# Performance work log

Hardware: AMD Instinct MI355X
Metric: run time of the kernel (lower is better)

## Reference

```python
import math
import jax, jax.numpy as jnp
from jax import lax
import numpy as np

D_MODEL = 1024
BATCH = 32
SEQ = 2048
DEPTH = 4
DEC_BATCH = 8
DEC_SEQ = 32
PAST_LEN = 1024

CHUNK = 64
Q_BLOCK = 128
D_MIX = D_MODEL
DA_HEADS = 4
DA_WIDTH = D_MIX // 2
DA_DV = DA_WIDTH // DA_HEADS
DA_DK = DA_DV // 2
ROT_DIM = DA_DK // 4
ROPE_THETA = 500000.0
GM_WIDTH = D_MIX - DA_WIDTH
GM_GROUPS = 4
GM_CH = GM_WIDTH // GM_GROUPS
GM_CHUNK = 128
MEM_LEN = 256
X_HEADS = 4
X_DH = D_MODEL // X_HEADS
D_FF = 2816
CONV_W = 3
EPS = 1e-6
DA_QK_COLS = DA_HEADS * 2 * DA_DK
IN_COLS = 2 * DA_QK_COLS + DA_WIDTH + 2 * GM_WIDTH
NEG = float(np.finfo(np.float32).min)


def rmsnorm(x, g):
    xf = x.astype(jnp.float32)
    y = xf * lax.rsqrt(jnp.mean(xf * xf, axis=-1, keepdims=True) + EPS)
    return (y * g.astype(jnp.float32)).astype(x.dtype)


def partial_rope(x, pos):
    half = ROT_DIM // 2
    inv = ROPE_THETA ** (-jnp.arange(half, dtype=jnp.float32) / half)
    ang = pos.astype(jnp.float32)[:, None] * inv[None, :]
    cos = jnp.cos(ang)[:, None, None, :]
    sin = jnp.sin(ang)[:, None, None, :]
    x1 = x[..., :half].astype(jnp.float32)
    x2 = x[..., half:ROT_DIM].astype(jnp.float32)
    rot = jnp.concatenate([x1 * cos - x2 * sin, x2 * cos + x1 * sin], axis=-1)
    return jnp.concatenate([rot.astype(x.dtype), x[..., ROT_DIM:]], axis=-1)


def diff_attn_block(q, k, v, q_pos, k_pos, lam):
    s = jnp.einsum('bqhmd,bkhmd->bhmqk', q, k,
                   preferred_element_type=jnp.float32) * (DA_DK ** -0.5)
    mask = (k_pos[None, :] // CHUNK) <= (q_pos[:, None] // CHUNK)
    s = jnp.where(mask, s, NEG)
    p = jax.nn.softmax(s, axis=-1)
    a = p[:, :, 0] - lam * p[:, :, 1]
    return jnp.einsum('bhqk,bkhd->bqhd', a.astype(v.dtype), v)


def diff_attention(q, k, v, q_pos, k_pos, lam):
    B, Sq = q.shape[0], q.shape[1]
    if Sq > Q_BLOCK and Sq % Q_BLOCK == 0:
        nb = Sq // Q_BLOCK
        qb = q.reshape(B, nb, Q_BLOCK, DA_HEADS, 2, DA_DK).transpose(1, 0, 2, 3, 4, 5)
        pb = q_pos.reshape(nb, Q_BLOCK)
        out = lax.map(lambda a: diff_attn_block(a[0], k, v, a[1], k_pos, lam), (qb, pb))
        return out.transpose(1, 0, 2, 3, 4).reshape(B, Sq, DA_HEADS, DA_DV)
    return diff_attn_block(q, k, v, q_pos, k_pos, lam)


def spatial_gate(u, gv, w_s, b_s):
    B, S = u.shape[0], u.shape[1]
    L = min(S, GM_CHUNK)
    n = S // L
    tri = jnp.tril(jnp.ones((L, L), dtype=bool))
    w = jnp.where(tri[None], w_s[:, :L, :L], 0.0)
    vc = gv.reshape(B, n, L, GM_GROUPS, GM_CH)
    s = jnp.einsum('gts,bnsgc->bntgc', w, vc) + b_s[:, :L].T[None, None, :, :, None]
    return u * s.reshape(B, S, GM_WIDTH)


def mem_kv(mem, norm_g, wk, wv, kg):
    B, M, _ = mem.shape
    m = rmsnorm(mem, norm_g)
    k = rmsnorm((m @ wk).reshape(B, M, X_HEADS, X_DH), kg)
    v = (m @ wv).reshape(B, M, X_HEADS, X_DH)
    return k, v


def cross_attend(h, mk, mv, wq, wo, qg):
    B, S, _ = h.shape
    q = rmsnorm((h @ wq).reshape(B, S, X_HEADS, X_DH), qg)
    s = jnp.einsum('bqhd,bkhd->bhqk', q, mk,
                   preferred_element_type=jnp.float32) * (X_DH ** -0.5)
    p = jax.nn.softmax(s, axis=-1)
    o = jnp.einsum('bhqk,bkhd->bqhd', p.astype(mv.dtype), mv).reshape(B, S, D_MODEL)
    return o @ wo


def conv_ffn(h, hist, w_up, conv_w, conv_b, w_down):
    S = h.shape[1]
    g, up = jnp.split(h @ w_up, 2, axis=-1)
    gp = jnp.concatenate([hist, g], axis=1)
    c = conv_b + sum(conv_w[j] * gp[:, j:j + S] for j in range(CONV_W))
    a = jax.nn.silu(c) * up
    return a @ w_down, gp[:, -(CONV_W - 1):]


def trunk_layer(x, pos, past_k, past_v, mem_k, mem_v, conv_hist, w, lam_init):
    B, S, _ = x.shape
    h = rmsnorm(x, w['norm_mix_g'])
    z = h @ w['w_in']
    c1 = DA_QK_COLS
    c2 = 2 * DA_QK_COLS
    c3 = c2 + DA_WIDTH
    c4 = c3 + GM_WIDTH
    q, k, v, u, gv = jnp.split(z, [c1, c2, c3, c4], axis=-1)
    q = partial_rope(rmsnorm(q.reshape(B, S, DA_HEADS, 2, DA_DK), w['da_q_norm_g']), pos)
    k = partial_rope(rmsnorm(k.reshape(B, S, DA_HEADS, 2, DA_DK), w['da_k_norm_g']), pos)
    v = v.reshape(B, S, DA_HEADS, DA_DV)
    if past_k is None:
        k_all, v_all, k_pos = k, v, pos
    else:
        k_all = jnp.concatenate([past_k, k], axis=1)
        v_all = jnp.concatenate([past_v, v], axis=1)
        k_pos = jnp.arange(past_k.shape[1] + S)
    f32 = jnp.float32
    lam = (jnp.exp(jnp.sum(w['lambda_q1'].astype(f32) * w['lambda_k1'].astype(f32)))
           - jnp.exp(jnp.sum(w['lambda_q2'].astype(f32) * w['lambda_k2'].astype(f32)))
           + lam_init)
    o = diff_attention(q, k_all, v_all, pos, k_pos, lam)
    o = (rmsnorm(o, w['da_subln_g']) * (1.0 - lam_init)).reshape(B, S, DA_WIDTH)
    u = jax.nn.gelu(u)
    gv = rmsnorm(jax.nn.gelu(gv).reshape(B, S, GM_GROUPS, GM_CH), w['gm_norm_g'])
    g_out = spatial_gate(u, gv, w['gm_w_s'], w['gm_b'])
    x = x + jnp.concatenate([o, g_out], axis=-1) @ w['w_out']
    x = x + cross_attend(rmsnorm(x, w['norm_x_g']), mem_k, mem_v,
                         w['wq_c'], w['wo_c'], w['xq_norm_g'])
    f, conv_state = conv_ffn(rmsnorm(x, w['norm_ffn_g']), conv_hist,
                             w['w_up'], w['conv_w'], w['conv_b'], w['w_down'])
    return x + f, k, v, gv, conv_state


def setup_inputs(seed: int = 0) -> dict:
    key = jax.random.key(seed)
    ks = iter(jax.random.split(key, 40))
    f32 = jnp.float32

    def nrm(shape, scale):
        return scale * jax.random.normal(next(ks), shape, f32)

    def gain(shape):
        return 1.0 + 0.05 * jax.random.normal(next(ks), shape, f32)

    return {
        'x_prompt': nrm((BATCH, SEQ, D_MODEL), 1.0),
        'x_sample': nrm((DEC_BATCH, DEC_SEQ, D_MODEL), 1.0),
        'cache_da_k': nrm((DEPTH, DEC_BATCH, PAST_LEN, DA_HEADS, 2, DA_DK), 1.0),
        'cache_da_v': nrm((DEPTH, DEC_BATCH, PAST_LEN, DA_HEADS, DA_DV), 1.0),
        'cache_mem_k': nrm((DEPTH, DEC_BATCH, MEM_LEN, X_HEADS, X_DH), 1.0),
        'cache_mem_v': nrm((DEPTH, DEC_BATCH, MEM_LEN, X_HEADS, X_DH), 1.0),
        'state_ffn_conv': nrm((DEPTH, DEC_BATCH, CONV_W - 1, D_FF), 1.0),
        'mem_prompt': nrm((BATCH, MEM_LEN, D_MODEL), 1.0),
        'norm_mix_g': gain((DEPTH, D_MODEL)),
        'w_in': nrm((DEPTH, D_MODEL, IN_COLS), D_MODEL ** -0.5),
        'da_q_norm_g': gain((DEPTH, DA_DK)),
        'da_k_norm_g': gain((DEPTH, DA_DK)),
        'lambda_q1': nrm((DEPTH, DA_DK), 0.1),
        'lambda_k1': nrm((DEPTH, DA_DK), 0.1),
        'lambda_q2': nrm((DEPTH, DA_DK), 0.1),
        'lambda_k2': nrm((DEPTH, DA_DK), 0.1),
        'da_subln_g': gain((DEPTH, DA_DV)),
        'gm_norm_g': gain((DEPTH, GM_CH)),
        'gm_w_s': nrm((DEPTH, GM_GROUPS, GM_CHUNK, GM_CHUNK), GM_CHUNK ** -0.5),
        'gm_b': nrm((DEPTH, GM_GROUPS, GM_CHUNK), 0.02),
        'w_out': nrm((DEPTH, D_MIX, D_MODEL), D_MIX ** -0.5),
        'norm_x_g': gain((DEPTH, D_MODEL)),
        'norm_mem_g': gain((DEPTH, D_MODEL)),
        'wq_c': nrm((DEPTH, D_MODEL, D_MODEL), D_MODEL ** -0.5),
        'wk_c': nrm((DEPTH, D_MODEL, D_MODEL), D_MODEL ** -0.5),
        'wv_c': nrm((DEPTH, D_MODEL, D_MODEL), D_MODEL ** -0.5),
        'wo_c': nrm((DEPTH, D_MODEL, D_MODEL), D_MODEL ** -0.5),
        'xq_norm_g': gain((DEPTH, X_DH)),
        'xk_norm_g': gain((DEPTH, X_DH)),
        'norm_ffn_g': gain((DEPTH, D_MODEL)),
        'w_up': nrm((DEPTH, D_MODEL, 2 * D_FF), D_MODEL ** -0.5),
        'conv_w': nrm((DEPTH, CONV_W, D_FF), CONV_W ** -0.5),
        'conv_b': nrm((DEPTH, D_FF), 0.02),
        'w_down': nrm((DEPTH, D_FF, D_MODEL), D_FF ** -0.5),
    }


def reference(x_prompt, x_sample, cache_da_k, cache_da_v, cache_mem_k, cache_mem_v,
              state_ffn_conv, mem_prompt, norm_mix_g, w_in, da_q_norm_g, da_k_norm_g,
              lambda_q1, lambda_k1, lambda_q2, lambda_k2, da_subln_g, gm_norm_g,
              gm_w_s, gm_b, w_out, norm_x_g, norm_mem_g, wq_c, wk_c, wv_c, wo_c,
              xq_norm_g, xk_norm_g, norm_ffn_g, w_up, conv_w, conv_b, w_down):
    S_p = x_prompt.shape[1]
    S_s = x_sample.shape[1]
    past = cache_da_k.shape[2]
    pos_p = jnp.arange(S_p)
    pos_s = past + jnp.arange(S_s)
    hist_p = jnp.zeros((x_prompt.shape[0], CONV_W - 1, D_FF), x_prompt.dtype)

    xp, xs = x_prompt, x_sample
    dk_p, dv_p, mk_p, mv_p, fc_p = [], [], [], [], []
    dk_s, dv_s, gv_s, fc_s = [], [], [], []
    for l in range(DEPTH):
        lam_init = 0.8 - 0.6 * math.exp(-0.3 * l)
        w = dict(norm_mix_g=norm_mix_g[l], w_in=w_in[l], da_q_norm_g=da_q_norm_g[l],
                 da_k_norm_g=da_k_norm_g[l], lambda_q1=lambda_q1[l], lambda_k1=lambda_k1[l],
                 lambda_q2=lambda_q2[l], lambda_k2=lambda_k2[l], da_subln_g=da_subln_g[l],
                 gm_norm_g=gm_norm_g[l], gm_w_s=gm_w_s[l], gm_b=gm_b[l], w_out=w_out[l],
                 norm_x_g=norm_x_g[l], wq_c=wq_c[l], wo_c=wo_c[l], xq_norm_g=xq_norm_g[l],
                 norm_ffn_g=norm_ffn_g[l], w_up=w_up[l], conv_w=conv_w[l],
                 conv_b=conv_b[l], w_down=w_down[l])
        mk, mv = mem_kv(mem_prompt, norm_mem_g[l], wk_c[l], wv_c[l], xk_norm_g[l])
        xp, k_new, v_new, _, conv_new = trunk_layer(
            xp, pos_p, None, None, mk, mv, hist_p, w, lam_init)
        dk_p.append(k_new); dv_p.append(v_new); mk_p.append(mk); mv_p.append(mv)
        fc_p.append(conv_new)
        xs, k_new, v_new, gv_new, conv_new = trunk_layer(
            xs, pos_s, cache_da_k[l], cache_da_v[l], cache_mem_k[l], cache_mem_v[l],
            state_ffn_conv[l], w, lam_init)
        dk_s.append(k_new); dv_s.append(v_new); gv_s.append(gv_new); fc_s.append(conv_new)

    return (xp, xs, jnp.stack(dk_p), jnp.stack(dv_p), jnp.stack(mk_p), jnp.stack(mv_p),
            jnp.stack(fc_p), jnp.stack(dk_s), jnp.stack(dv_s), jnp.stack(gv_s),
            jnp.stack(fc_s))
```

## Files before the change

### kernel.hip

```cpp
#include <hip/hip_runtime.h>
#include <hip/hip_cooperative_groups.h>
#include <cstdio>
#include <cstdint>
namespace cg = cooperative_groups;

#define LAS __attribute__((address_space(3)))
#define DI __device__ __forceinline__
typedef unsigned short bf16_t;
typedef short bf16x8 __attribute__((ext_vector_type(8)));
typedef float f32x4 __attribute__((ext_vector_type(4)));
typedef float f32x2 __attribute__((ext_vector_type(2)));
typedef float f32x16 __attribute__((ext_vector_type(16)));
typedef unsigned u32x4 __attribute__((ext_vector_type(4)));
typedef unsigned u32x2 __attribute__((ext_vector_type(2)));
typedef __bf16 bf16x2_t __attribute__((ext_vector_type(2)));

constexpr int DM = 1024, SEQ = 2048, NBATCH = 32, DEPTH = 4, RP = NBATCH * SEQ, DB = 8, DSEQ = 32, RS = DB * DSEQ, R = RP + RS;
constexpr int PAST = 1024, INC = 2560, DFF = 2816, UPC = 2 * DFF, MEMR = NBATCH * 256, NWAVES = 8, NTHR = 512;
constexpr float EPS = 1e-6f, LOG2E = 1.4426950408889634f;
constexpr float QSCALE = 0.125f * LOG2E;
constexpr float XSCALE = 0.0625f * LOG2E;

constexpr size_t O_Y = 0;
constexpr size_t O_DKP = (size_t)R * DM;
// ... 187 lines not shown
#undef PG8_WAIT_V
#undef PG8_WAIT_L
#undef PG8_BAR
#undef PG8_SCHED
}

#define EPI_ROWS_BEGIN _Pragma("unroll") for (int ai = 0; ai < 2; ++ai) _Pragma("unroll") for (int m = 0; m < 4; ++m) { const int row = u.pm * BM + ai * HALF + wr * 64 + m * 16 + fr;
#define EPI_ROWS_END }


DI void store_pair_transposed(bf16_t* Tcol0, int pitch, int r, int fr, unsigned w01, unsigned w23, unsigned w45, unsigned w67) {
    const bool odd = fr & 1;
    const unsigned s0 = odd ? w01 : w45, s1 = odd ? w23 : w67;
    const unsigned r0 = __shfl_xor(s0, 1), r1 = __shfl_xor(s1, 1);
    const unsigned X0 = odd ? r0 : w01, X1 = odd ? r1 : w23, Y0 = odd ? w45 : r0, Y1 = odd ? w67 : r1;
    bf16_t* base = Tcol0 + (size_t)(odd ? 4 : 0) * pitch + (r & ~1);
    *(unsigned*)(base) = (X0 & 0xffffu) | (Y0 << 16);
    *(unsigned*)(base + pitch) = (X0 >> 16) | (Y0 & 0xffff0000u);
    *(unsigned*)(base + 2 * (size_t)pitch) = (X1 & 0xffffu) | (Y1 << 16);
    *(unsigned*)(base + 3 * (size_t)pitch) = (X1 >> 16) | (Y1 & 0xffff0000u);
}
struct EpiIn {
    static constexpr bool PERM = true;
    bf16_t* Z; const acc_t* ssq; float* dvp; float* dvs; bf16_t* VT;
    DI void operator()(const f32x4 (&acc)[2][2][4][2], const Unit& u, int wr, int wc, int fr, int fq) const {
        const int colb = u.pn * BM + wc * 32 + 8 * fq;
        EPI_ROWS_BEGIN
            const float rs = rstd_of(acc_get(ssq + row, 1.0f / SSQ_SCALE), 1.0f / DM);
#pragma unroll
            for (int bj = 0; bj < 2; ++bj) { const int col = colb + bj * HALF; f32x4 v0 = acc[ai][bj][m][0] * rs, v1 = acc[ai][bj][m][1] * rs;
                if (u.pn == 4 || u.pn == 5) { float* dst = (row < RP ? dvp + (size_t)row * 512 : dvs + (size_t)(row - RP) * 512) + (col - 1024); *(f32x4*)dst = v0; *(f32x4*)(dst + 4) = v1;
                    if (u.pm < RP / BM) store_pair_transposed(VT + ((size_t)(row >> 11) * 512 + (col - 1024)) * SEQ, SEQ, row & (SEQ - 1), fr, pk2(v0[0], v0[1]), pk2(v0[2], v0[3]), pk2(v1[0], v1[1]), pk2(v1[2], v1[3])); }
                else { if (u.pn >= 6) {
#pragma unroll
                        for (int j = 0; j < 4; ++j) { v0[j] = gelu_t(v0[j]); v1[j] = gelu_t(v1[j]); } }
                    u32x4 w; w.x = pk2(v0[0], v0[1]); w.y = pk2(v0[2], v0[3]); w.z = pk2(v1[0], v1[1]); w.w = pk2(v1[2], v1[3]);
                    *(u32x4*)(Z + (size_t)row * INC + col) = w; } }
        EPI_ROWS_END
    }
};
struct EpiKV {
    static constexpr bool PERM = true;
    bf16_t* MK; const float* ssq; float* mvp; bf16_t* MVT;
    DI void operator()(const f32x4 (&acc)[2][2][4][2], const Unit& u, int wr, int wc, int fr, int fq) const {
        const int colb = (u.pn & 3) * BM + wc * 32 + 8 * fq;
        EPI_ROWS_BEGIN
            const float rs = rstd_of(ssq[row], 1.0f / DM);
#pragma unroll
            for (int bj = 0; bj < 2; ++bj) { const int col = colb + bj * HALF; const f32x4 v0 = acc[ai][bj][m][0] * rs, v1 = acc[ai][bj][m][1] * rs;
                if (u.pn >= 4) { float* dst = mvp + (size_t)row * DM + col; *(f32x4*)dst = v0; *(f32x4*)(dst + 4) = v1;
                    store_pair_transposed(MVT + ((size_t)(row >> 8) * DM + col) * 256, 256, row & 255, fr, pk2(v0[0], v0[1]), pk2(v0[2], v0[3]), pk2(v1[0], v1[1]), pk2(v1[2], v1[3])); }
                else { u32x4 w; w.x = pk2(v0[0], v0[1]); w.y = pk2(v0[2], v0[3]); w.z = pk2(v1[0], v1[1]); w.w = pk2(v1[2], v1[3]); *(u32x4*)(MK + (size_t)row * DM + col) = w; } }
        EPI_ROWS_END
    }
};
struct EpiRes {
    static constexpr bool PERM = true;
    float* Y; bf16_t* XB; acc_t* ssq_next;
    DI void operator()(const f32x4 (&acc)[2][2][4][2], const Unit& u, int wr, int wc, int fr, int fq) const {
        const int colb = u.pn * BM + wc * 32 + 8 * fq;
        EPI_ROWS_BEGIN
            float ss = 0.f;
#pragma unroll
// ... 149 lines not shown
    const float* xp = p->in[0]; const float* xs = p->in[1];
    for (int row0 = gw; row0 < R; row0 += 4 * ngw) {
        f32x4 v[4][4];
#pragma unroll
        for (int i = 0; i < 4; ++i) { const int row = row0 + i * ngw; if (row < R) { const float* src = row < RP ? xp + (size_t)row * DM : xs + (size_t)(row - RP) * DM;
#pragma unroll
            for (int j = 0; j < 4; ++j) v[i][j] = *(const f32x4*)(src + 4 * lane + 256 * j); } }
#pragma unroll
        for (int i = 0; i < 4; ++i) { const int row = row0 + i * ngw; if (row < R) { float ss = 0.f;
#pragma unroll
            for (int j = 0; j < 4; ++j) { const f32x4 x = v[i][j]; u32x2 w; w.x = pk2(x[0], x[1]); w.y = pk2(x[2], x[3]); *(u32x2*)(XB + (size_t)row * DM + 4 * lane + 256 * j) = w;
                ss += (x[0] * x[0] + x[1] * x[1]) + (x[2] * x[2] + x[3] * x[3]); }
            ss = wave_sum(ss); if (lane == 0) ssq[row] = (acc_t)(ss * SSQ_SCALE); } }
    }
    float* ssqm = (float*)(p->ws + WS_SSQM); bf16_t* MB = (bf16_t*)(p->ws + WS_MB);
    for (int row = gw; row < MEMR; row += ngw) {
        const float* src = p->in[7] + (size_t)row * DM; float ss = 0.f;
#pragma unroll
        for (int j = 0; j < 4; ++j) { const f32x4 v = *(const f32x4*)(src + 4 * lane + 256 * j);
            u32x2 w; w.x = pk2(v[0], v[1]); w.y = pk2(v[2], v[3]); *(u32x2*)(MB + (size_t)row * DM + 4 * lane + 256 * j) = w;
            ss += (v[0] * v[0] + v[1] * v[1]) + (v[2] * v[2] + v[3] * v[3]); }
        ss = wave_sum(ss); if (lane == 0) ssqm[row] = ss;
    }
    for (int i = R + gw * 64 + lane; i < DEPTH * 3 * R; i += ngw * 64) ssq[i] = 0ull;
}

DI void qk_post_row(bf16_t* Z, int row, const u32x4 w0, const u32x4 w1, const float* qg, const float* kg, float* dkp, float* dks, int lane) {
    bf16_t* ptr = Z + (size_t)row * INC + lane * 16;
    float a[8], b[8]; unpack8(w0, a); unpack8(w1, b);
    float ss = 0.f;
#pragma unroll
    for (int i = 0; i < 8; ++i) ss += a[i] * a[i] + b[i] * b[i];
    ss += __shfl_xor(ss, 1); ss += __shfl_xor(ss, 2);
    const float rs = rstd_of(ss, 1.0f / 64.f);
    const bool isq = lane < 32;
    const float* g = (isq ? qg : kg) + (lane & 3) * 16;
#pragma unroll
    for (int i = 0; i < 8; ++i) { a[i] *= rs * g[i]; b[i] *= rs * g[8 + i]; }
    const int pos = row < RP ? (row & (SEQ - 1)) : PAST + ((row - RP) & (DSEQ - 1));
    if ((lane & 3) == 0) {
        const float fp = (float)pos;
        const float hi[8] = {1.5905761719e-01f, 3.0853271484e-02f, 5.9814453125e-03f, 1.1606216431e-03f, 2.2506713867e-04f, 4.3630599976e-05f, 8.4638595581e-06f, 1.6409903765e-06f};
        const float lo[8] = {9.7325901152e-05f, 1.0491919966e-05f, 3.7404001887e-06f, 4.1998173828e-08f, 1.1940367806e-08f, 1.7352817849e-08f, 4.7125015001e-10f, 4.3588632703e-10f};
#pragma unroll
        for (int i = 0; i < 8; ++i) {
            float t = fp * hi[i]; t = t - rintf(t); t += fp * lo[i];
// ... 96 lines not shown
#pragma unroll
        for (int rg = 0; rg < 4; ++rg) { const int c0 = (2 * cp + cc) * 32 + 8 * rg + 4 * hi;
            const u32x2 uv = uw[cc][rg];
            u32x2 o; o.x = pk2(bflo(uv.x) * (acc[cc][4 * rg] + bias), bfhi(uv.x) * (acc[cc][4 * rg + 1] + bias)); o.y = pk2(bflo(uv.y) * (acc[cc][4 * rg + 2] + bias), bfhi(uv.y) * (acc[cc][4 * rg + 3] + bias));
            *(u32x2*)(H + (size_t)row * DM + 512 + g * 128 + c0) = o; }
    __syncthreads();
}
DI void gate_sample_unit(int un, const bf16_t* Z, bf16_t* H, const float* Wsl, const float* gmb, const float* gmg, float* gvs, LAS unsigned char* lds, int tid, int wid, int lane) {
    const int b = un >> 2, g = un & 3, row0 = RP + b * DSEQ;
    LAS float* gvn = (LAS float*)lds;
    for (int s = wid; s < DSEQ; s += NWAVES) {
        const unsigned w = *(const unsigned*)(Z + (size_t)(row0 + s) * INC + 2048 + g * 128 + 2 * lane);
        const float v0 = bflo(w), v1 = bfhi(w); const float ss = wave_sum(v0 * v0 + v1 * v1); const float rs = rstd_of(ss, 1.0f / 128.f);
        const float n0 = v0 * rs * gmg[2 * lane], n1 = v1 * rs * gmg[2 * lane + 1];
        gvn[s * 128 + 2 * lane] = n0; gvn[s * 128 + 2 * lane + 1] = n1;
        *(f32x2*)(gvs + (size_t)(b * DSEQ + s) * 512 + g * 128 + 2 * lane) = (f32x2){n0, n1};
    }
    LAS float* wl_ = gvn + DSEQ * 128;
    for (int i = tid; i < DSEQ * DSEQ; i += NTHR) wl_[(i >> 5) * 33 + (i & 31)] = Wsl[(size_t)g * 128 * 128 + (i >> 5) * 128 + (i & 31)];
    __syncthreads();
#pragma unroll
    for (int k = 0; k < 8; ++k) { const int idx = tid + NTHR * k, t = idx >> 7, c = idx & 127; float acc = 0.f;
        const LAS float* wr_ = wl_ + t * 33;
#pragma unroll 4
        for (int s = 0; s < DSEQ; ++s) acc += (s <= t ? wr_[s] : 0.f) * gvn[s * 128 + c];
        const float uu = bflo((unsigned)Z[(size_t)(row0 + t) * INC + 1536 + g * 128 + c]);
        const unsigned pw = pk2(uu * (acc + gmb[g * 128 + t]), 0.f);
        H[(size_t)(row0 + t) * DM + 512 + g * 128 + c] = (bf16_t)(pw & 0xffffu); }
    __syncthreads();
}

DI void diff_attn_unit(int b, int h, int qb, const bf16_t* Z, const bf16_t* VT, bf16_t* H, float lam, const float* subg, float oscale, LAS unsigned char* lds, int wid, int lane) {
    const int r32 = lane & 31, hi = lane >> 5, mp = wid >> 2, wq = wid & 3;
    const int qrow = b * SEQ + qb * 128 + wq * 32 + r32;
    bf16x8 qf[4];
#pragma unroll
    for (int ks = 0; ks < 4; ++ks) qf[ks] = *(const bf16x8*)(Z + (size_t)qrow * INC + h * 128 + mp * 64 + ks * 16 + hi * 8);
    const int ntile = 2 * qb + 2, mylast = 2 * qb + (wq >> 1);
    const bf16_t* kg[2]; const bf16_t* vg[2];
#pragma unroll
    for (int i = 0; i < 2; ++i) { const int q = i * 8 + wid;
        { const int row = 4 * q + (lane >> 4), c = (lane & 15) ^ (row & 15); kg[i] = Z + (size_t)(b * SEQ + row) * INC + 512 + h * 128 + c * 8; }
        { const int row = 8 * q + (lane >> 3), c = (lane & 7) ^ (row & 7); vg[i] = VT + (size_t)((b * 4 + h) * 128 + row) * SEQ + c * 8; } }
#define DA_ISSUE(t, buf) do { _Pragma("unroll") for (int i_ = 0; i_ < 2; ++i_) { \
        __builtin_amdgcn_global_load_lds((const unsigned*)(kg[i_] + (size_t)(t) * 64 * INC), (LAS unsigned*)(lds + (buf) * 32768 + (i_ * 8 + wid) * 1024), 16, 0, 0); \
        __builtin_amdgcn_global_load_lds((const unsigned*)(vg[i_] + (size_t)(t) * 64), (LAS unsigned*)(lds + (buf) * 32768 + 16384 + (i_ * 8 + wid) * 1024), 16, 0, 0); } } while (0)
    f32x16 O[4];
// ... 198 lines not shown
            *(u32x4*)(A2s + (size_t)(sb * DSEQ + r0 + i) * DFF + c0) = pack8(a); }
    }
}
#define XB_TMO      128
#define XB_XCNT(j)  (256  + 64 * (j))
#define XB_XSUB(j)  (1280 + 64 * (j))
#define XB_XGEN(j)  (2304 + 64 * (j))
#define XB_TOP      3328
#define XB_TOPGEN   3392
#define XCD_BAR_WORDS 3456
#define XB_SPIN_CAP (1u << 18)

DI unsigned xb_ld(unsigned* p)              { return __hip_atomic_load(p, __ATOMIC_RELAXED, __HIP_MEMORY_SCOPE_AGENT); }
DI unsigned xb_add(unsigned* p, unsigned v) { return __hip_atomic_fetch_add(p, v, __ATOMIC_RELAXED, __HIP_MEMORY_SCOPE_AGENT); }
DI unsigned xb_xcc_id() { return (unsigned)__builtin_amdgcn_s_getreg((3 << 11) | 20) & 0xFu; }
#define XB_SPIN(cond, bar) do { unsigned _sp = 0; while (cond) { __builtin_amdgcn_s_sleep(1); \
    if ((++_sp & 255u) == 0u) { if (xb_ld(&(bar)[XB_TMO])) break; if (_sp > XB_SPIN_CAP) { atomicAdd(&(bar)[XB_TMO], 1u); break; } } } } while (0)

struct XcdBarrier {
    unsigned* bar; unsigned x;
    volatile LAS unsigned* st;
};

DI bool xb_tid0(int wid) { return wid == 0 && __builtin_amdgcn_mbcnt_hi(~0u, __builtin_amdgcn_mbcnt_lo(~0u, 0u)) == 0u; }
DI XcdBarrier xcd_barrier_post(unsigned* bar, volatile LAS unsigned* st, int wid) {
    XcdBarrier b; b.bar = bar; b.x = xb_xcc_id(); b.st = st;
    if (xb_tid0(wid)) (void)xb_add(&bar[XB_XCNT(b.x)], 1u);
    return b;
}
DI void xcd_barrier_complete(unsigned* bar, unsigned x, unsigned& nloc, unsigned& nx) {
    const unsigned G = gridDim.x * gridDim.y * gridDim.z;
    unsigned sum, cnt, mine, sp = 0u;
    for (;;) {
        sum = 0u; cnt = 0u; mine = 0u;
#pragma unroll
        for (unsigned j = 0; j < 16; ++j) { const unsigned c = xb_ld(&bar[XB_XCNT(j)]); sum += c; cnt += (c > 0u) ? 1u : 0u; mine = (j == x) ? c : mine; }
        if (sum == G) break;
        __builtin_amdgcn_s_sleep(1);
        if ((++sp & 255u) == 0u) { if (xb_ld(&bar[XB_TMO])) break; if (sp > XB_SPIN_CAP) { atomicAdd(&bar[XB_TMO], 1u); break; } }
    }
    nloc = mine > 0u ? mine : 1u; nx = cnt > 0u ? cnt : 1u;
}

DI void xcd_barrier(const XcdBarrier& b, int wid) {
    asm volatile("s_waitcnt vmcnt(0)" ::: "memory");
    __syncthreads();
    if (xb_tid0(wid)) {
// ... 8 lines not shown
            asm volatile("s_waitcnt vmcnt(0)" ::: "memory");
            const unsigned og = xb_add(&bar[XB_TOP], 1u);
            const unsigned tg = og / nx;
            if (og + 1u == (tg + 1u) * nx) xb_add(&bar[XB_TOPGEN], 1u);
            else XB_SPIN(xb_ld(&bar[XB_TOPGEN]) == tg, bar);
            __builtin_amdgcn_fence(__ATOMIC_ACQUIRE, "agent");
            xb_add(&bar[XB_XGEN(b.x)], 1u);
            asm volatile("s_waitcnt vmcnt(0)" ::: "memory");
        } else {
            XB_SPIN(xb_ld(&bar[XB_XGEN(b.x)]) == gen, bar);
            __builtin_amdgcn_fence(__ATOMIC_ACQUIRE, "agent");
            asm volatile("s_waitcnt vmcnt(0)" ::: "memory");
        }
    }
    __syncthreads();
}

__global__ void __launch_bounds__(NTHR, 2) fwd_megakernel(Params p_unused) {
    extern __shared__ __attribute__((aligned(16))) unsigned char lds_raw[];
    LAS unsigned char* lds = (LAS unsigned char*)lds_raw;
    cg::grid_group grid = cg::this_grid();
    const int G = gridDim.x, bx = blockIdx.x, ngw = G * NWAVES;
const int wid_s = __builtin_amdgcn_readfirstlane((int)threadIdx.x >> 6);
#define LAUNDER_T int wid = wid_s; asm volatile("" : "+s"(wid)); unsigned m1_ = ~0u; asm volatile("" : "+s"(m1_)); const int lane = (int)__builtin_amdgcn_mbcnt_hi(m1_, __builtin_amdgcn_mbcnt_lo(m1_, 0u)); const int tid = (wid << 6) | lane, gw = bx * NWAVES + wid; (void)gw;
    { LAUNDER_T
      if (bx == 0) { unsigned* bw = (unsigned*)(kparams()->ws + WS_BAR); for (int i = tid; i < XCD_BAR_WORDS; i += NTHR) bw[i] = 0u; }
      if (tid < 2) ((LAS unsigned*)(lds + 131072 + 256))[tid] = 0u;
      phase_prologue(lds, gw, ngw, wid, lane); }
    grid.sync();
    XcdBarrier xbar = xcd_barrier_post((unsigned*)(kparams()->ws + WS_BAR), (volatile LAS unsigned*)(lds + 131072 + 256), wid_s);
#define GRID_SYNC() xcd_barrier(xbar, wid_s)

#define LAUNDER_L LAUNDER_T int l = l_; asm volatile("" : "+s"(l)); const KParams p = kparams(); unsigned char* ws = p->ws; float* outp = p->out; (void)outp;
#define WL ((const bf16_t*)(ws + WS_W) + (size_t)l * WL_STRIDE)
#define SSQ(n) ((acc_t*)(ws + WS_SSQ) + (size_t)(l * 3 + (n)) * R)
    for (int l_ = 0; l_ < DEPTH; ++l_) {
        { LAUNDER_L
          { pg8::SchedStd S; S.init((const bf16_t*)(ws + WS_XB), DM, WL + WL_IN, DM, R, INC, G, bx);
            pg8::EpiIn E{(bf16_t*)(ws + WS_Z), SSQ(0), outp + O_DVP + (size_t)l * RP * 512, outp + O_DVS + (size_t)l * RS * 512, (bf16_t*)(ws + WS_VT)}; pg8::gemm_phase(lds, tid, DM, DM, DM, S, E); }
          if (l == 0) { pg8::SchedStd S; S.init((const bf16_t*)(ws + WS_MB), DM, WL + WL_K, DM, MEMR, 2 * DM, G, bx);
            pg8::EpiKV E{(bf16_t*)(ws + WS_MK), (const float*)(ws + WS_SSQM), outp + O_MVP + (size_t)l * MEMR * DM, (bf16_t*)(ws + WS_MVT)}; pg8::gemm_phase(lds, tid, DM, DM, DM, S, E); } }
        GRID_SYNC();

        { LAUNDER_L
            bf16_t* Z = (bf16_t*)(ws + WS_Z); bf16_t* H = (bf16_t*)(ws + WS_H); bf16_t* MK = (bf16_t*)(ws + WS_MK);
            float* dkp = outp + O_DKP + (size_t)l * RP * 512; float* dks = outp + O_DKS + (size_t)l * RS * 512;
            float* mkp = outp + O_MKP + (size_t)l * MEMR * DM;
            const float* qg = p->in[10] + l * 64; const float* kg = p->in[11] + l * 64;
            qk_post_rows(Z, gw, ngw, qg, kg, dkp, dks, lane);
            memk_post_rows(MK, gw, ngw, p->in[28] + l * 256, p->in[27] + l * 256, mkp, lane);
            acc_t* ssqq = (acc_t*)(ws + WS_SSQQ); acc_t* lsum = (acc_t*)(ws + WS_LSUM);
            for (int i = gw * 64 + lane; i < R * 4; i += ngw * 64) ssqq[i] = 0ull;
            for (int i = gw * 64 + lane; i < RP * 4; i += ngw * 64) lsum[i] = 0ull;
            __syncthreads();
            const float* Wsl = p->in[18] + (size_t)l * 4 * 128 * 128; const float* gmb = p->in[19] + l * 512; const float* gmg = p->in[17] + l * 128;
            int cached_g = -1;
            for (int un = bx; un < NBATCH * 16 * 4; un += G) gate_unit(un, cached_g, Z, H, Wsl, gmb, gmg, lds, tid, wid, lane);
            for (int un = bx; un < DB * 4; un += G) gate_sample_unit(un, Z, H, Wsl, gmb, gmg, outp + O_GVS + (size_t)l * RS * 512, lds, tid, wid, lane);
        }
        GRID_SYNC();

        { LAUNDER_L
            const bf16_t* Z = (const bf16_t*)(ws + WS_Z); bf16_t* H = (bf16_t*)(ws + WS_H); const bf16_t* VT = (const bf16_t*)(ws + WS_VT);
            const float lam_init = lam_init_of(l);
            float lam;
            { const float a = wave_sum(p->in[12][l * 64 + lane] * p->in[13][l * 64 + lane]), b = wave_sum(p->in[14][l * 64 + lane] * p->in[15][l * 64 + lane]);
              lam = __builtin_bit_cast(float, __builtin_amdgcn_readfirstlane(__builtin_bit_cast(int, expf(a) - expf(b) + lam_init))); }
            const float* subg = p->in[16] + l * 128; const float oscale = 1.0f - lam_init;
            for (int pr = bx; pr < NBATCH * 4 * 8; pr += G) { const int bh = pr >> 3, s = pr & 7;
                diff_attn_unit(bh >> 2, bh & 3, s, Z, VT, H, lam, subg, oscale, lds, wid, lane);
                diff_attn_unit(bh >> 2, bh & 3, 15 - s, Z, VT, H, lam, subg, oscale, lds, wid, lane); }
            for (int base = bx * 4; base < RS * 4; base += G * 4) { diff_attn_sample_pair(base + (wid >> 1), wid & 1, l, p->in[2], p->in[3], outp, Z, H, lam, subg, oscale, lds, wid, lane); __syncthreads(); }
        }
        GRID_SYNC();

        { LAUNDER_L pg8::SchedStd S; S.init((const bf16_t*)(ws + WS_H), DM, WL + WL_OUT, DM, R, DM, G, bx); pg8::EpiRes E{nullptr, (bf16_t*)(ws + WS_XB), SSQ(1)}; pg8::gemm_phase(lds, tid, DM, DM, DM, S, E); }
        if (l_ + 1 < DEPTH && bx >= 4) { LAUNDER_T int ln = l_ + 1; asm volatile("" : "+s"(ln));
            convert_layer_weights(ln, 0, (LAS float*)(lds + wid * 16384), (bx - 4) * NWAVES + wid, (G - 4) * NWAVES, lane); }
        GRID_SYNC();

        { LAUNDER_L pg8::SchedStd S; S.init((const bf16_t*)(ws + WS_XB), DM, WL + WL_Q, DM, R, DM, G, bx); pg8::EpiQ E{(bf16_t*)(ws + WS_Q), SSQ(1), (acc_t*)(ws + WS_SSQQ)}; pg8::gemm_phase(lds, tid, DM, DM, DM, S, E); }
        if (l_ + 1 < DEPTH && bx >= 4) { LAUNDER_T int ln = l_ + 1; asm volatile("" : "+s"(ln));
            convert_layer_weights(ln, 1, (LAS float*)(lds + wid * 16384), (bx - 4) * NWAVES + wid, (G - 4) * NWAVES, lane); }
        GRID_SYNC();

        { LAUNDER_L
          { pg8::SchedX S{G, bx, (const char*)(ws + WS_Q), (const char*)(ws + WS_MK), (size_t)256 * DM * 2, (size_t)256 * 2}; pg8::EpiS E{(bf16_t*)(ws + WS_P), (const acc_t*)(ws + WS_SSQQ), (acc_t*)(ws + WS_LSUM)}; pg8::gemm_phase(lds, tid, 256, DM, DM, S, E); }
          for (int base = bx * 4; base < RS * 4; base += G * 4) { cross_attn_sample_pair(base + (wid >> 1), wid & 1, l, p->in[4], p->in[5], (const bf16_t*)(ws + WS_Q), (const acc_t*)(ws + WS_SSQQ), p->in[27] + l * 256, (bf16_t*)(ws + WS_H), lds, wid, lane); __syncthreads(); } }

        { LAUNDER_L pg8::SchedX S{G, bx, (const char*)(ws + WS_P), (const char*)(ws + WS_MVT), (size_t)DM * 256 * 2, (size_t)256 * 256 * 2}; pg8::EpiPV E{(bf16_t*)(ws + WS_H), (const acc_t*)(ws + WS_LSUM)}; pg8::gemm_phase(lds, tid, 256, DM, 256, S, E); }
        GRID_SYNC();

        { LAUNDER_L pg8::SchedStd S; S.init((const bf16_t*)(ws + WS_H), DM, WL + WL_O, DM, R, DM, G, bx); pg8::EpiRes E{nullptr, (bf16_t*)(ws + WS_XB), SSQ(2)}; pg8::gemm_phase(lds, tid, DM, DM, DM, S, E); }
        if (l_ + 1 < DEPTH && bx >= 4) { LAUNDER_T int ln = l_ + 1; asm volatile("" : "+s"(ln));
            convert_layer_weights(ln, 2, (LAS float*)(lds + wid * 16384), (bx - 4) * NWAVES + wid, (G - 4) * NWAVES, lane); }
        GRID_SYNC();

        { LAUNDER_L pg8::SchedStd S; S.init((const bf16_t*)(ws + WS_XB), DM, WL + WL_UP, DM, R, UPC, G, bx);
          pg8::EpiUpAct E{(bf16_t*)(ws + WS_A2), SSQ(2), (bf16_t*)(ws + WS_GS), (bf16_t*)(ws + WS_US), (bf16_t*)(ws + WS_SG), p->in[31] + (size_t)l * 3 * DFF, p->in[32] + (size_t)l * DFF,
                              outp + O_FCP + (size_t)l * NBATCH * 2 * DFF, outp + O_FCS + (size_t)l * DB * 2 * DFF}; pg8::gemm_phase(lds, tid, DM, DM, DM, S, E); }
        GRID_SYNC();

        { LAUNDER_L
            const float* cw = p->in[31] + (size_t)l * 3 * DFF; const float* cb = p->in[32] + (size_t)l * DFF; const float* hist = p->in[6] + (size_t)l * DB * 2 * DFF;
            for (int item = bx * NTHR + tid; item < (RP / 64) * 2 * (DFF / 8); item += G * NTHR) act_fix_item(item, (const bf16_t*)(ws + WS_GS), (const bf16_t*)(ws + WS_US), (bf16_t*)(ws + WS_A2), cw, cb);
            for (int item = bx * NTHR + tid; item < DB * (DFF / 8); item += G * NTHR) act_sample_item(item, (const bf16_t*)(ws + WS_SG), (bf16_t*)(ws + WS_A2) + (size_t)RP * DFF, cw, cb, hist);
        }
        GRID_SYNC();

        { LAUNDER_L pg8::SchedStd S; S.init((const bf16_t*)(ws + WS_A2), DFF, WL + WL_DN, DFF, R, DM, G, bx);
          pg8::EpiRes E{(l + 1 < DEPTH) ? nullptr : outp + O_Y, (bf16_t*)(ws + WS_XB), (l + 1 < DEPTH) ? (acc_t*)(ws + WS_SSQ) + (size_t)((l + 1) * 3) * R : nullptr}; pg8::gemm_phase(lds, tid, DFF, DFF, DFF, S, E); }
        { LAUNDER_L
          if (l + 1 < DEPTH) { const bf16_t* wn = (const bf16_t*)(ws + WS_W) + (size_t)(l + 1) * WL_STRIDE;
            pg8::SchedStd S2; S2.init((const bf16_t*)(ws + WS_MB), DM, wn + WL_K, DM, MEMR, 2 * DM, G - 4, bx - 4);
            pg8::EpiKV E2{(bf16_t*)(ws + WS_MK), (const float*)(ws + WS_SSQM), outp + O_MVP + (size_t)(l + 1) * MEMR * DM, (bf16_t*)(ws + WS_MVT)}; pg8::gemm_phase(lds, tid, DM, DM, DM, S2, E2); } }
        GRID_SYNC();
    }
}

extern "C" void kernel_launch(void* const* d_in, const int* in_sizes, int n_in, void* d_out, int out_size, void* d_ws, size_t ws_size, hipStream_t stream) {
    static int grid = 0;
    if (grid == 0) {
        if (n_in != 34 || (size_t)out_size != O_END || ws_size < WS_END) {
            fprintf(stderr, "kernel_launch: unexpected problem: n_in %d out_size %d (want %zu) ws %zu (need %zu); nothing launched\n", n_in, out_size, (size_t)O_END, ws_size, (size_t)WS_END); grid = -1; return; }
        int dev = 0, cus = 0, per_cu = 0;
        (void)hipGetDevice(&dev); (void)hipDeviceGetAttribute(&cus, hipDeviceAttributeMultiprocessorCount, dev);
        if (hipFuncSetAttribute((const void*)fwd_megakernel, hipFuncAttributeMaxDynamicSharedMemorySize, LDS_BYTES) != hipSuccess) { fprintf(stderr, "kernel_launch: hipFuncSetAttribute failed\n"); }
        if (hipOccupancyMaxActiveBlocksPerMultiprocessor(&per_cu, (const void*)fwd_megakernel, NTHR, LDS_BYTES) != hipSuccess || per_cu < 1) { fprintf(stderr, "kernel_launch: occupancy query says %d\n", per_cu); per_cu = 1; }
        (void)hipGetLastError();
        grid = cus * 1;
        if (grid <= 0) grid = 256;
    }
    if (grid < 0) return;
    Params p{};
    for (int i = 0; i < 34; ++i) p.in[i] = (const float*)d_in[i];
    p.out = (float*)d_out; p.ws = (unsigned char*)d_ws;
    void* args[] = {&p};
// ... 4 lines not shown
```

Measured before the change: 12.22 ms.

## Fuse QK-norm and rotary into input-projection GEMM epilogue with precomputed rope table

Moves the per-head QK RMSNorm, partial rotary embedding and k-cache output from a separate pass over Z into the input-projection GEMM epilogue. Per-head sums of squares are reduced across waves through LDS with a barrier, and cos/sin values come from a table precomputed once in the workspace. This removes a full re-read and re-write of the q/k columns of Z each layer, at the cost of a heavier epilogue and an in-epilogue barrier. It also raises the unroll factor of the gMLP sample loop and launders a few scalars through inline asm to steer register allocation.

```diff
diff --git a/kernel.hip b/kernel.hip
--- a/kernel.hip
+++ b/kernel.hip
@@ -233,23 +233,70 @@
 }
 struct EpiIn {
     static constexpr bool PERM = true;
-    bf16_t* Z; const acc_t* ssq; float* dvp; float* dvs; bf16_t* VT;
+    bf16_t* Z; const acc_t* ssq; float* dvp; float* dvs; bf16_t* VT; LAS float* xl; const float* qg; const float* kg; float* dkp; float* dks; const float* rope;
     DI void operator()(const f32x4 (&acc)[2][2][4][2], const Unit& u, int wr, int wc, int fr, int fq) const {
         const int colb = u.pn * BM + wc * 32 + 8 * fq;
+        if (u.pn < 4) {
+            int fr_ = fr, fq_ = fq, wc_ = wc, wr_ = wr; asm volatile("" : "+v"(fr_), "+v"(fq_), "+s"(wc_), "+s"(wr_));
+            const int wv = wr_ * 4 + wc_;
+            _Pragma("unroll") for (int ai = 0; ai < 2; ++ai) _Pragma("unroll") for (int m = 0; m < 4; ++m) { const int row = u.pm * BM + ai * HALF + wr_ * 64 + m * 16 + fr_;
+                const float rs = rstd_of(acc_get_i(ssq, (unsigned)row, 1.0f / SSQ_SCALE), 1.0f / DM);
+#pragma unroll
+                for (int bj = 0; bj < 2; ++bj) { const f32x4 v0 = acc[ai][bj][m][0] * rs, v1 = acc[ai][bj][m][1] * rs;
+                    float ss = (v0[0] * v0[0] + v0[1] * v0[1]) + (v0[2] * v0[2] + v0[3] * v0[3]) + (v1[0] * v1[0] + v1[1] * v1[1]) + (v1[2] * v1[2] + v1[3] * v1[3]);
+                    ss += __shfl_xor(ss, 16); ss += __shfl_xor(ss, 32);
+                    if (fq_ == 0) xl[(wv * 2 + bj) * 128 + ai * 64 + m * 16 + fr_] = ss; }
+            }
+            asm volatile("s_waitcnt lgkmcnt(0)" ::: "memory"); __builtin_amdgcn_s_barrier(); asm volatile("" ::: "memory");
+            int pnv = u.pn; asm volatile("" : "+s"(pnv));
+            const bool isq = pnv < 2, ropew = (wc_ & 1) == 0;
+            const float* gp = (isq ? qg : kg) + (wc_ & 1) * 32 + 8 * fq_;
+            const f32x4 g0 = *(const f32x4*)gp, g1 = *(const f32x4*)(gp + 4);
+            _Pragma("unroll") for (int ai = 0; ai < 2; ++ai) _Pragma("unroll") for (int m = 0; m < 4; ++m) { const int row = u.pm * BM + ai * HALF + wr_ * 64 + m * 16 + fr_;
+                const float rs = rstd_of(acc_get_i(ssq, (unsigned)row, 1.0f / SSQ_SCALE), 1.0f / DM);
+                const int pos = row < RP ? (row & (SEQ - 1)) : PAST + ((row - RP) & (DSEQ - 1));
+                f32x4 c0 = {1.f, 1.f, 1.f, 1.f}, c1 = c0, s0 = {0.f, 0.f, 0.f, 0.f}, s1 = s0;
+                if (ropew) { const f32x4* tp = (const f32x4*)(rope + pos * 16); c0 = tp[0]; c1 = tp[1]; s0 = tp[2]; s1 = tp[3]; }
+#pragma unroll
+                for (int bj = 0; bj < 2; ++bj) { const int col = (u.pn * BM + wc_ * 32 + 8 * fq_) + bj * HALF;
+                    const int ri = bj * 128 + ai * 64 + m * 16 + fr_;
+                    const float tot = xl[(wv & ~1) * 256 + ri] + xl[(wv | 1) * 256 + ri];
+                    const float rn = rs * rstd_of(tot, 1.0f / 64.f);
+                    float x[8];
+#pragma unroll
+                    for (int j = 0; j < 4; ++j) { x[j] = acc[ai][bj][m][0][j] * rn * g0[j]; x[4 + j] = acc[ai][bj][m][1][j] * rn * g1[j]; }
+                    if (ropew) {
+#pragma unroll
+                        for (int j = 0; j < 8; ++j) { const float other = __shfl_xor(x[j], 16);
+                            const float sn = j < 4 ? s0[j & 3] : s1[j & 3], cs = j < 4 ? c0[j & 3] : c1[j & 3];
+                            const float r0 = x[j] * cs - other * sn, r1 = x[j] * cs + other * sn;
+                            x[j] = fq_ == 0 ? r0 : (fq_ == 1 ? r1 : x[j]); } }
+                    if (!isq) { float* dst = (row < RP ? dkp + (size_t)row * 512 : dks + (size_t)(row - RP) * 512) + (col - 512);
+                        *(f32x4*)dst = (f32x4){x[0], x[1], x[2], x[3]}; *(f32x4*)(dst + 4) = (f32x4){x[4], x[5], x[6], x[7]}; }
+                    else {
+#pragma unroll
+                        for (int j = 0; j < 8; ++j) x[j] *= QSCALE; }
+                    u32x4 w; w.x = pk2(x[0], x[1]); w.y = pk2(x[2], x[3]); w.z = pk2(x[4], x[5]); w.w = pk2(x[6], x[7]);
+                    *(u32x4*)(Z + (size_t)row * INC + col) = w; }
+                asm volatile("" ::: "memory");
+            }
+            return;
+        }
         EPI_ROWS_BEGIN
             const float rs = rstd_of(acc_get(ssq + row, 1.0f / SSQ_SCALE), 1.0f / DM);
 #pragma unroll
             for (int bj = 0; bj < 2; ++bj) { const int col = colb + bj * HALF; f32x4 v0 = acc[ai][bj][m][0] * rs, v1 = acc[ai][bj][m][1] * rs;
                 if (u.pn == 4 || u.pn == 5) { float* dst = (row < RP ? dvp + (size_t)row * 512 : dvs + (size_t)(row - RP) * 512) + (col - 1024); *(f32x4*)dst = v0; *(f32x4*)(dst + 4) = v1;
                     if (u.pm < RP / BM) store_pair_transposed(VT + ((size_t)(row >> 11) * 512 + (col - 1024)) * SEQ, SEQ, row & (SEQ - 1), fr, pk2(v0[0], v0[1]), pk2(v0[2], v0[3]), pk2(v1[0], v1[1]), pk2(v1[2], v1[3])); }
-                else { if (u.pn >= 6) {
-#pragma unroll
-                        for (int j = 0; j < 4; ++j) { v0[j] = gelu_t(v0[j]); v1[j] = gelu_t(v1[j]); } }
+                else {
+#pragma unroll
+                    for (int j = 0; j < 4; ++j) { v0[j] = gelu_t(v0[j]); v1[j] = gelu_t(v1[j]); }
                     u32x4 w; w.x = pk2(v0[0], v0[1]); w.y = pk2(v0[2], v0[3]); w.z = pk2(v1[0], v1[1]); w.w = pk2(v1[2], v1[3]);
                     *(u32x4*)(Z + (size_t)row * INC + col) = w; } }
         EPI_ROWS_END
     }
 };
+
 struct EpiKV {
     static constexpr bool PERM = true;
     bf16_t* MK; const float* ssq; float* mvp; bf16_t* MVT;
@@ -445,6 +492,12 @@
             ss += (v[0] * v[0] + v[1] * v[1]) + (v[2] * v[2] + v[3] * v[3]); }
         ss = wave_sum(ss); if (lane == 0) ssqm[row] = ss;
     }
+    { float* rope = (float*)(p->ws + WS_END);
+      const float hi_[8] = {1.5905761719e-01f, 3.0853271484e-02f, 5.9814453125e-03f, 1.1606216431e-03f, 2.2506713867e-04f, 4.3630599976e-05f, 8.4638595581e-06f, 1.6409903765e-06f};
+      const float lo_[8] = {9.7325901152e-05f, 1.0491919966e-05f, 3.7404001887e-06f, 4.1998173828e-08f, 1.1940367806e-08f, 1.7352817849e-08f, 4.7125015001e-10f, 4.3588632703e-10f};
+      for (int pos = gw * 64 + lane; pos < 2080; pos += ngw * 64) { const float fp = (float)pos;
+#pragma unroll
+          for (int j = 0; j < 8; ++j) { float t = fp * hi_[j]; t = t - rintf(t); t += fp * lo_[j]; rope[pos * 16 + j] = __builtin_amdgcn_cosf(t); rope[pos * 16 + 8 + j] = __builtin_amdgcn_sinf(t); } } }
     for (int i = R + gw * 64 + lane; i < DEPTH * 3 * R; i += ngw * 64) ssq[i] = 0ull;
 }
 
@@ -587,7 +640,7 @@
 #pragma unroll
     for (int k = 0; k < 8; ++k) { const int idx = tid + NTHR * k, t = idx >> 7, c = idx & 127; float acc = 0.f;
         const LAS float* wr_ = wl_ + t * 33;
-#pragma unroll 4
+#pragma unroll 16
         for (int s = 0; s < DSEQ; ++s) acc += (s <= t ? wr_[s] : 0.f) * gvn[s * 128 + c];
         const float uu = bflo((unsigned)Z[(size_t)(row0 + t) * INC + 1536 + g * 128 + c]);
         const unsigned pw = pk2(uu * (acc + gmb[g * 128 + t]), 0.f);
@@ -832,7 +885,7 @@
     volatile LAS unsigned* st;
 };
 
-DI bool xb_tid0(int wid) { return wid == 0 && __builtin_amdgcn_mbcnt_hi(~0u, __builtin_amdgcn_mbcnt_lo(~0u, 0u)) == 0u; }
+DI bool xb_tid0(int wid) { unsigned m_ = ~0u; int w_ = wid; asm volatile("" : "+s"(m_), "+s"(w_)); return w_ == 0 && __builtin_amdgcn_mbcnt_hi(m_, __builtin_amdgcn_mbcnt_lo(m_, 0u)) == 0u; }
 DI XcdBarrier xcd_barrier_post(unsigned* bar, volatile LAS unsigned* st, int wid) {
     XcdBarrier b; b.bar = bar; b.x = xb_xcc_id(); b.st = st;
     if (xb_tid0(wid)) (void)xb_add(&bar[XB_XCNT(b.x)], 1u);
@@ -887,7 +940,7 @@
     cg::grid_group grid = cg::this_grid();
     const int G = gridDim.x, bx = blockIdx.x, ngw = G * NWAVES;
 const int wid_s = __builtin_amdgcn_readfirstlane((int)threadIdx.x >> 6);
-#define LAUNDER_T int wid = wid_s; asm volatile("" : "+s"(wid)); unsigned m1_ = ~0u; asm volatile("" : "+s"(m1_)); const int lane = (int)__builtin_amdgcn_mbcnt_hi(m1_, __builtin_amdgcn_mbcnt_lo(m1_, 0u)); const int tid = (wid << 6) | lane, gw = bx * NWAVES + wid; (void)gw;
+#define LAUNDER_T int wid = wid_s, bx_ = bx; asm volatile("" : "+s"(wid), "+s"(bx_)); unsigned m1_ = ~0u; asm volatile("" : "+s"(m1_)); const int lane = (int)__builtin_amdgcn_mbcnt_hi(m1_, __builtin_amdgcn_mbcnt_lo(m1_, 0u)); const int tid = (wid << 6) | lane, gw = bx * NWAVES + wid; (void)gw;
     { LAUNDER_T
       if (bx == 0) { unsigned* bw = (unsigned*)(kparams()->ws + WS_BAR); for (int i = tid; i < XCD_BAR_WORDS; i += NTHR) bw[i] = 0u; }
       if (tid < 2) ((LAS unsigned*)(lds + 131072 + 256))[tid] = 0u;
@@ -901,18 +954,15 @@
 #define SSQ(n) ((acc_t*)(ws + WS_SSQ) + (size_t)(l * 3 + (n)) * R)
     for (int l_ = 0; l_ < DEPTH; ++l_) {
         { LAUNDER_L
-          { pg8::SchedStd S; S.init((const bf16_t*)(ws + WS_XB), DM, WL + WL_IN, DM, R, INC, G, bx);
-            pg8::EpiIn E{(bf16_t*)(ws + WS_Z), SSQ(0), outp + O_DVP + (size_t)l * RP * 512, outp + O_DVS + (size_t)l * RS * 512, (bf16_t*)(ws + WS_VT)}; pg8::gemm_phase(lds, tid, DM, DM, DM, S, E); }
-          if (l == 0) { pg8::SchedStd S; S.init((const bf16_t*)(ws + WS_MB), DM, WL + WL_K, DM, MEMR, 2 * DM, G, bx);
+          { pg8::SchedStd S; S.init((const bf16_t*)(ws + WS_XB), DM, WL + WL_IN, DM, R, INC, G, bx_);
+            pg8::EpiIn E{(bf16_t*)(ws + WS_Z), SSQ(0), outp + O_DVP + (size_t)l * RP * 512, outp + O_DVS + (size_t)l * RS * 512, (bf16_t*)(ws + WS_VT), (LAS float*)(lds + 131072 + 1024), p->in[10] + l * 64, p->in[11] + l * 64, outp + O_DKP + (size_t)l * RP * 512, outp + O_DKS + (size_t)l * RS * 512, (const float*)(ws + WS_END)}; pg8::gemm_phase(lds, tid, DM, DM, DM, S, E); }
+          if (l == 0) { pg8::SchedStd S; S.init((const bf16_t*)(ws + WS_MB), DM, WL + WL_K, DM, MEMR, 2 * DM, G, bx_);
             pg8::EpiKV E{(bf16_t*)(ws + WS_MK), (const float*)(ws + WS_SSQM), outp + O_MVP + (size_t)l * MEMR * DM, (bf16_t*)(ws + WS_MVT)}; pg8::gemm_phase(lds, tid, DM, DM, DM, S, E); } }
         GRID_SYNC();
 
         { LAUNDER_L
             bf16_t* Z = (bf16_t*)(ws + WS_Z); bf16_t* H = (bf16_t*)(ws + WS_H); bf16_t* MK = (bf16_t*)(ws + WS_MK);
-            float* dkp = outp + O_DKP + (size_t)l * RP * 512; float* dks = outp + O_DKS + (size_t)l * RS * 512;
             float* mkp = outp + O_MKP + (size_t)l * MEMR * DM;
-            const float* qg = p->in[10] + l * 64; const float* kg = p->in[11] + l * 64;
-            qk_post_rows(Z, gw, ngw, qg, kg, dkp, dks, lane);
             memk_post_rows(MK, gw, ngw, p->in[28] + l * 256, p->in[27] + l * 256, mkp, lane);
             acc_t* ssqq = (acc_t*)(ws + WS_SSQQ); acc_t* lsum = (acc_t*)(ws + WS_LSUM);
             for (int i = gw * 64 + lane; i < R * 4; i += ngw * 64) ssqq[i] = 0ull;
@@ -939,29 +989,29 @@
         }
         GRID_SYNC();
 
-        { LAUNDER_L pg8::SchedStd S; S.init((const bf16_t*)(ws + WS_H), DM, WL + WL_OUT, DM, R, DM, G, bx); pg8::EpiRes E{nullptr, (bf16_t*)(ws + WS_XB), SSQ(1)}; pg8::gemm_phase(lds, tid, DM, DM, DM, S, E); }
+        { LAUNDER_L pg8::SchedStd S; S.init((const bf16_t*)(ws + WS_H), DM, WL + WL_OUT, DM, R, DM, G, bx_); pg8::EpiRes E{nullptr, (bf16_t*)(ws + WS_XB), SSQ(1)}; pg8::gemm_phase(lds, tid, DM, DM, DM, S, E); }
         if (l_ + 1 < DEPTH && bx >= 4) { LAUNDER_T int ln = l_ + 1; asm volatile("" : "+s"(ln));
             convert_layer_weights(ln, 0, (LAS float*)(lds + wid * 16384), (bx - 4) * NWAVES + wid, (G - 4) * NWAVES, lane); }
         GRID_SYNC();
 
-        { LAUNDER_L pg8::SchedStd S; S.init((const bf16_t*)(ws + WS_XB), DM, WL + WL_Q, DM, R, DM, G, bx); pg8::EpiQ E{(bf16_t*)(ws + WS_Q), SSQ(1), (acc_t*)(ws + WS_SSQQ)}; pg8::gemm_phase(lds, tid, DM, DM, DM, S, E); }
+        { LAUNDER_L pg8::SchedStd S; S.init((const bf16_t*)(ws + WS_XB), DM, WL + WL_Q, DM, R, DM, G, bx_); pg8::EpiQ E{(bf16_t*)(ws + WS_Q), SSQ(1), (acc_t*)(ws + WS_SSQQ)}; pg8::gemm_phase(lds, tid, DM, DM, DM, S, E); }
         if (l_ + 1 < DEPTH && bx >= 4) { LAUNDER_T int ln = l_ + 1; asm volatile("" : "+s"(ln));
             convert_layer_weights(ln, 1, (LAS float*)(lds + wid * 16384), (bx - 4) * NWAVES + wid, (G - 4) * NWAVES, lane); }
         GRID_SYNC();
 
         { LAUNDER_L
-          { pg8::SchedX S{G, bx, (const char*)(ws + WS_Q), (const char*)(ws + WS_MK), (size_t)256 * DM * 2, (size_t)256 * 2}; pg8::EpiS E{(bf16_t*)(ws + WS_P), (const acc_t*)(ws + WS_SSQQ), (acc_t*)(ws + WS_LSUM)}; pg8::gemm_phase(lds, tid, 256, DM, DM, S, E); }
+          { pg8::SchedX S{G, bx_, (const char*)(ws + WS_Q), (const char*)(ws + WS_MK), (size_t)256 * DM * 2, (size_t)256 * 2}; pg8::EpiS E{(bf16_t*)(ws + WS_P), (const acc_t*)(ws + WS_SSQQ), (acc_t*)(ws + WS_LSUM)}; pg8::gemm_phase(lds, tid, 256, DM, DM, S, E); }
           for (int base = bx * 4; base < RS * 4; base += G * 4) { cross_attn_sample_pair(base + (wid >> 1), wid & 1, l, p->in[4], p->in[5], (const bf16_t*)(ws + WS_Q), (const acc_t*)(ws + WS_SSQQ), p->in[27] + l * 256, (bf16_t*)(ws + WS_H), lds, wid, lane); __syncthreads(); } }
 
-        { LAUNDER_L pg8::SchedX S{G, bx, (const char*)(ws + WS_P), (const char*)(ws + WS_MVT), (size_t)DM * 256 * 2, (size_t)256 * 256 * 2}; pg8::EpiPV E{(bf16_t*)(ws + WS_H), (const acc_t*)(ws + WS_LSUM)}; pg8::gemm_phase(lds, tid, 256, DM, 256, S, E); }
+        { LAUNDER_L pg8::SchedX S{G, bx_, (const char*)(ws + WS_P), (const char*)(ws + WS_MVT), (size_t)DM * 256 * 2, (size_t)256 * 256 * 2}; pg8::EpiPV E{(bf16_t*)(ws + WS_H), (const acc_t*)(ws + WS_LSUM)}; pg8::gemm_phase(lds, tid, 256, DM, 256, S, E); }
         GRID_SYNC();
 
-        { LAUNDER_L pg8::SchedStd S; S.init((const bf16_t*)(ws + WS_H), DM, WL + WL_O, DM, R, DM, G, bx); pg8::EpiRes E{nullptr, (bf16_t*)(ws + WS_XB), SSQ(2)}; pg8::gemm_phase(lds, tid, DM, DM, DM, S, E); }
+        { LAUNDER_L pg8::SchedStd S; S.init((const bf16_t*)(ws + WS_H), DM, WL + WL_O, DM, R, DM, G, bx_); pg8::EpiRes E{nullptr, (bf16_t*)(ws + WS_XB), SSQ(2)}; pg8::gemm_phase(lds, tid, DM, DM, DM, S, E); }
         if (l_ + 1 < DEPTH && bx >= 4) { LAUNDER_T int ln = l_ + 1; asm volatile("" : "+s"(ln));
             convert_layer_weights(ln, 2, (LAS float*)(lds + wid * 16384), (bx - 4) * NWAVES + wid, (G - 4) * NWAVES, lane); }
         GRID_SYNC();
 
-        { LAUNDER_L pg8::SchedStd S; S.init((const bf16_t*)(ws + WS_XB), DM, WL + WL_UP, DM, R, UPC, G, bx);
+        { LAUNDER_L pg8::SchedStd S; S.init((const bf16_t*)(ws + WS_XB), DM, WL + WL_UP, DM, R, UPC, G, bx_);
           pg8::EpiUpAct E{(bf16_t*)(ws + WS_A2), SSQ(2), (bf16_t*)(ws + WS_GS), (bf16_t*)(ws + WS_US), (bf16_t*)(ws + WS_SG), p->in[31] + (size_t)l * 3 * DFF, p->in[32] + (size_t)l * DFF,
                               outp + O_FCP + (size_t)l * NBATCH * 2 * DFF, outp + O_FCS + (size_t)l * DB * 2 * DFF}; pg8::gemm_phase(lds, tid, DM, DM, DM, S, E); }
         GRID_SYNC();
@@ -973,11 +1023,11 @@
         }
         GRID_SYNC();
 
-        { LAUNDER_L pg8::SchedStd S; S.init((const bf16_t*)(ws + WS_A2), DFF, WL + WL_DN, DFF, R, DM, G, bx);
+        { LAUNDER_L pg8::SchedStd S; S.init((const bf16_t*)(ws + WS_A2), DFF, WL + WL_DN, DFF, R, DM, G, bx_);
           pg8::EpiRes E{(l + 1 < DEPTH) ? nullptr : outp + O_Y, (bf16_t*)(ws + WS_XB), (l + 1 < DEPTH) ? (acc_t*)(ws + WS_SSQ) + (size_t)((l + 1) * 3) * R : nullptr}; pg8::gemm_phase(lds, tid, DFF, DFF, DFF, S, E); }
         { LAUNDER_L
           if (l + 1 < DEPTH) { const bf16_t* wn = (const bf16_t*)(ws + WS_W) + (size_t)(l + 1) * WL_STRIDE;
-            pg8::SchedStd S2; S2.init((const bf16_t*)(ws + WS_MB), DM, wn + WL_K, DM, MEMR, 2 * DM, G - 4, bx - 4);
+            pg8::SchedStd S2; S2.init((const bf16_t*)(ws + WS_MB), DM, wn + WL_K, DM, MEMR, 2 * DM, G - 4, bx_ - 4);
             pg8::EpiKV E2{(bf16_t*)(ws + WS_MK), (const float*)(ws + WS_SSQM), outp + O_MVP + (size_t)(l + 1) * MEMR * DM, (bf16_t*)(ws + WS_MVT)}; pg8::gemm_phase(lds, tid, DM, DM, DM, S2, E2); } }
         GRID_SYNC();
     }
```

After: 12.20 ms. Within noise of the previous version (-0.1%).
